# Optimization experiments

Hardware: AMD Instinct MI355X
Metric: run time of the kernel (lower is better)

The kernel has to match this reference:

```python
"""Hybrid decoder layer: macaron SwiGLU half-step -> parallel gated token mixers
(sliding-window GQA with attention sinks + ALiBi, and causal multi-scale pooling)
-> macaron SwiGLU half-step -> final RMSNorm.

Input  x: (BATCH, SEQ, D_MODEL) float32.
Output  : (BATCH, SEQ, D_MODEL).
Per-layer parameters carry a leading DEPTH axis.
"""
import jax, jax.numpy as jnp
from jax import lax
import numpy as np

D_MODEL = 1024
BATCH = 4
SEQ = 8192
DEPTH = 1

N_Q_HEADS = 16
N_KV_HEADS = 2
HEAD_DIM = 64
Q_PER_KV = N_Q_HEADS // N_KV_HEADS
WINDOW = 128
BLOCK = 128
ATTN_WIDTH = N_Q_HEADS * HEAD_DIM
KV_WIDTH = N_KV_HEADS * HEAD_DIM
POOL_WINDOWS = (2, 4, 8, 16)
N_POOL_GROUPS = len(POOL_WINDOWS)
POOL_WIDTH = 512
POOL_GROUP = POOL_WIDTH // N_POOL_GROUPS
D_FF = 2816
NORM_EPS = 1e-6
IN_SPLITS = tuple(int(s) for s in np.cumsum([ATTN_WIDTH, KV_WIDTH, KV_WIDTH, POOL_WIDTH, D_MODEL]))
IN_WIDTH = ATTN_WIDTH + 2 * KV_WIDTH + POOL_WIDTH + 2 * D_MODEL


def alibi_slopes():
    h = np.arange(1, N_Q_HEADS + 1, dtype=np.float32)
    return jnp.asarray(2.0 ** (-8.0 * h / N_Q_HEADS), dtype=jnp.float32).reshape(N_KV_HEADS, Q_PER_KV)


def rmsnorm(x, g):
    xf = x.astype(jnp.float32)
    y = xf * lax.rsqrt(jnp.mean(xf * xf, axis=-1, keepdims=True) + NORM_EPS)
    return (y * g.astype(jnp.float32)).astype(x.dtype)


def swiglu(x, w_up, w_down):
    a, b = jnp.split(x @ w_up, 2, axis=-1)
    return (jax.nn.silu(a) * b) @ w_down


def sliding_window_attention(q, k, v, sinks):
    B, S, _ = q.shape
    nb = S // BLOCK
    q = q.reshape(B, nb, BLOCK, N_KV_HEADS, Q_PER_KV, HEAD_DIM)
    k = k.reshape(B, S, N_KV_HEADS, HEAD_DIM)
    v = v.reshape(B, S, N_KV_HEADS, HEAD_DIM)
    pad = jnp.zeros((B, BLOCK, N_KV_HEADS, HEAD_DIM), k.dtype)

    def band(t):
        cur = t.reshape(B, nb, BLOCK, N_KV_HEADS, HEAD_DIM)
        prev = jnp.concatenate([pad, t[:, :S - BLOCK]], axis=1).reshape(B, nb, BLOCK, N_KV_HEADS, HEAD_DIM)
        return jnp.concatenate([prev, cur], axis=2)

    kb, vb = band(k), band(v)
    scale = HEAD_DIM ** -0.5
    scores = jnp.einsum('bnqhgd,bnkhd->bnhgqk', q, kb, preferred_element_type=jnp.float32) * scale
    qi = jnp.arange(BLOCK)[:, None] + BLOCK
    kj = jnp.arange(2 * BLOCK)[None, :]
    dist = (qi - kj)
    blk = jnp.arange(nb)[:, None, None]
    valid = (dist >= 0)[None] & (dist < WINDOW)[None] & (blk * BLOCK - BLOCK + kj[None] >= 0)
    slopes = alibi_slopes()[:, :, None, None]
    scores = scores - slopes * dist.astype(jnp.float32)
    scores = jnp.where(valid[None, :, None, None], scores, -jnp.inf)
    sink = sinks.astype(jnp.float32).reshape(N_KV_HEADS, Q_PER_KV)[:, :, None, None]
    m = jnp.maximum(jnp.max(scores, axis=-1, keepdims=True), sink)
    p = jnp.exp(scores - m)
    probs = p / (jnp.sum(p, axis=-1, keepdims=True) + jnp.exp(sink - m))
    out = jnp.einsum('bnhgqk,bnkhd->bnqhgd', probs.astype(vb.dtype), vb)
    return out.reshape(B, S, ATTN_WIDTH)


def multiscale_pool(z, w_mix, scale):
    B, S, _ = z.shape
    zf = z.astype(jnp.float32)
    c = jnp.concatenate([jnp.zeros((B, 1, POOL_WIDTH), jnp.float32), jnp.cumsum(zf, axis=1)], axis=1)
    t = jnp.arange(S)
    outs = []
    for gi, w in enumerate(POOL_WINDOWS):
        cg = c[:, :, gi * POOL_GROUP:(gi + 1) * POOL_GROUP]
        prev = jnp.concatenate([jnp.zeros((B, w - 1, POOL_GROUP), jnp.float32), cg[:, :S - w + 1]], axis=1)
        cnt = jnp.minimum(t + 1, w).astype(jnp.float32)[None, :, None]
        outs.append((cg[:, 1:] - prev) / cnt)
    pooled = (jnp.concatenate(outs, axis=-1) - zf).astype(z.dtype)
    pooled = pooled.reshape(B, S, N_POOL_GROUPS, POOL_GROUP)
    mixed = jnp.einsum('bsgc,gcd->bsgd', pooled, w_mix).reshape(B, S, POOL_WIDTH)
    return mixed * scale


def setup_inputs(seed: int = 0) -> dict:
    key = jax.random.key(seed)
    ks = jax.random.split(key, 20)
    f32 = jnp.float32

    def nrm(k, shape, fan_in):
        return jax.random.normal(k, shape, f32) * (fan_in ** -0.5)

    def gain(k, shape):
        return 1.0 + 0.02 * jax.random.normal(k, shape, f32)

    L = DEPTH
    return {
        "x": jax.random.normal(ks[0], (BATCH, SEQ, D_MODEL), f32),
        "ffn1_norm": gain(ks[1], (L, D_MODEL)),
        "ffn1_w_up": nrm(ks[2], (L, D_MODEL, 2 * D_FF), D_MODEL),
        "ffn1_w_down": nrm(ks[3], (L, D_FF, D_MODEL), D_FF),
        "mix_norm": gain(ks[4], (L, D_MODEL)),
        "w_in": nrm(ks[5], (L, D_MODEL, IN_WIDTH), D_MODEL),
        "sinks": jax.random.normal(ks[6], (L, N_Q_HEADS), f32),
        "w_attn_up": nrm(ks[7], (L, ATTN_WIDTH, D_MODEL), ATTN_WIDTH),
        "pool_w_mix": nrm(ks[8], (L, N_POOL_GROUPS, POOL_GROUP, POOL_GROUP), POOL_GROUP),
        "pool_scale": gain(ks[9], (L, POOL_WIDTH)),
        "w_pool_up": nrm(ks[10], (L, POOL_WIDTH, D_MODEL), POOL_WIDTH),
        "w_out": nrm(ks[11], (L, D_MODEL, D_MODEL), D_MODEL),
        "ffn2_norm": gain(ks[12], (L, D_MODEL)),
        "ffn2_w_up": nrm(ks[13], (L, D_MODEL, 2 * D_FF), D_MODEL),
        "ffn2_w_down": nrm(ks[14], (L, D_FF, D_MODEL), D_FF),
        "final_norm": gain(ks[15], (D_MODEL,)),
    }


def reference(x, ffn1_norm, ffn1_w_up, ffn1_w_down, mix_norm, w_in, sinks, w_attn_up,
              pool_w_mix, pool_scale, w_pool_up, w_out, ffn2_norm, ffn2_w_up, ffn2_w_down,
              final_norm):
    h = x
    for l in range(DEPTH):
        h = h + 0.5 * swiglu(rmsnorm(h, ffn1_norm[l]), ffn1_w_up[l], ffn1_w_down[l])
        u = rmsnorm(h, mix_norm[l])
        q, k, v, z, g_attn, g_pool = jnp.split(u @ w_in[l], IN_SPLITS, axis=-1)
        a = sliding_window_attention(q, k, v, sinks[l]) @ w_attn_up[l]
        p = multiscale_pool(z, pool_w_mix[l], pool_scale[l]) @ w_pool_up[l]
        merged = jax.nn.sigmoid(g_attn) * a + jax.nn.sigmoid(g_pool) * p
        h = h + merged @ w_out[l]
        h = h + 0.5 * swiglu(rmsnorm(h, ffn2_norm[l]), ffn2_w_up[l], ffn2_w_down[l])
    return rmsnorm(h, final_norm)
```

## Files before the change

kernel.hip:

```cpp
#include <hip/hip_runtime.h>
#include <hip/hip_cooperative_groups.h>
#include <cstdio>
#include <cstdint>
namespace cg = cooperative_groups;
namespace pg8 {
#define PG8_LAS __attribute__((address_space(3)))
typedef unsigned short bf16_t;
typedef short bf16x8 __attribute__((ext_vector_type(8)));
typedef float f32x4 __attribute__((ext_vector_type(4)));
typedef unsigned u32x4 __attribute__((ext_vector_type(4)));
constexpr int BM = 256, BK = 64, HALF = 128, HTB = HALF * BK * 2  , STAGE_BYTES = 8 * HTB, NXCD = 8, WGM = 8;

__host__ __device__ __forceinline__ int lds_byte(int r, int c) { const int st = (r >> 4) * 2 + (c >> 5), rr = r & 15, cc = c & 31, ob = rr * 64 + cc * 2; return st * 1024 + (ob ^ (((ob >> 9) & 1) << 5)); }
__host__ __device__ __forceinline__ void stage_rc(int b, int& R, int& C) { const int st = b / 1024, sb = b % 1024, swz = sb ^ (((sb >> 9) & 1) << 5); R = (st >> 1) * 16 + swz / 64; C = (st & 1) * 32 + (swz % 64) / 2; }
__host__ __device__ __forceinline__ int perm32(int rho) { const int n = rho >> 4, i = rho & 15; return 8 * (i >> 2) + 4 * n + (i & 3); }

struct Unit { int pm, pn; };
struct Gemm { const bf16_t* A; const bf16_t* Bt; int M, N, K, lda, ldb; };

struct StaticOrder {
    int nM, nN, nwg, G, c;
    __host__ __device__ void init(int M, int N, int G_, int c_) { nM = M / BM; nN = N / BM; nwg = nM * nN; G = G_; c = c_; }
    __host__ __device__ bool next(int i, Unit& u) const {
        const long L = (long)i * G + c; if (L >= nwg) return false;
        int wgid = (int)L; { const int q = nwg / NXCD, r = nwg % NXCD, xcd = wgid % NXCD, off = wgid / NXCD; wgid = (xcd < r ? xcd * (q + 1) : r * (q + 1) + (xcd - r) * q) + off; }
        const int nig = WGM * nN, gid = wgid / nig, fm = gid * WGM, gsz = (nM - fm) < WGM ? (nM - fm) : WGM;
        u.pm = fm + ((wgid % nig) % gsz); u.pn = (wgid % nig) / gsz; return true;
    }
    __device__ __forceinline__ void a_ready(const Unit&) const {}
    __device__ __forceinline__ void done(const Unit&) const {}
};

__device__ __forceinline__ unsigned cvt_pk_bf16(float lo, float hi) { unsigned r; asm volatile("v_cvt_pk_bf16_f32 %0, %1, %2" : "=v"(r) : "v"(lo), "v"(hi)); return r; }
typedef unsigned u32x2 __attribute__((ext_vector_type(2)));
constexpr float LOG2E = 1.4426950408889634f;
__device__ __forceinline__ float rstd_of(float ssq) { return __builtin_amdgcn_rsqf(ssq * (1.0f / 1024.0f) + 1e-6f); }
__device__ __forceinline__ float sigmoid_f(float v) { return __builtin_amdgcn_rcpf(1.0f + __builtin_amdgcn_exp2f(-v * LOG2E)); }
__device__ __forceinline__ float bf_lo(unsigned w) { return __uint_as_float(w << 16); }
__device__ __forceinline__ float bf_hi(unsigned w) { return __uint_as_float(w & 0xffff0000u); }

struct EpiSwiglu {
    static constexpr bool PERM = true, AFTER_DRAIN = false;
    bf16_t* O; int ldc; const float* ssq;
    __device__ __forceinline__ void operator()(const f32x4 (&acc)[2][2][4][2], const Unit& u, int wr, int wc, int fr, int fq) const {
        const int row0 = u.pm * BM + wr * 64 + fr, col0 = u.pn * HALF + wc * 32 + 8 * fq;
#pragma unroll
        for (int ai = 0; ai < 2; ++ai)
#pragma unroll
            for (int m = 0; m < 4; ++m) { const int row = row0 + ai * HALF + m * 16; const float rs = rstd_of(ssq[row]);
                float o[8];
#pragma unroll
                for (int n = 0; n < 2; ++n)
#pragma unroll
                    for (int e = 0; e < 4; ++e) { const float a = acc[ai][0][m][n][e] * rs, b = acc[ai][1][m][n][e] * rs; o[4 * n + e] = a * sigmoid_f(a) * b; }
                u32x4 w; w.x = cvt_pk_bf16(o[0], o[1]); w.y = cvt_pk_bf16(o[2], o[3]); w.z = cvt_pk_bf16(o[4], o[5]); w.w = cvt_pk_bf16(o[6], o[7]);
                *(u32x4*)(O + (size_t)row * ldc + col0) = w; }
    }
};
struct EpiResid {
    static constexpr bool PERM = false, AFTER_DRAIN = false;
    const float* base; float* out; bf16_t* hb; float* ssq; float alpha;
    __device__ __forceinline__ void operator()(const f32x4 (&acc)[2][2][4][2], const Unit& u, int wr, int wc, int fr, int fq) const {
        const int row0 = u.pm * BM + wr * 64 + fr, col0 = u.pn * BM + wc * 32 + 4 * fq;
#pragma unroll
        for (int ai = 0; ai < 2; ++ai)
#pragma unroll
            for (int m = 0; m < 4; ++m) { const int row = row0 + ai * HALF + m * 16; const size_t off = (size_t)row * 1024 + col0; float s = 0.f;
#pragma unroll
                for (int bj = 0; bj < 2; ++bj)
#pragma unroll
                    for (int n = 0; n < 2; ++n) { const size_t o2 = off + bj * HALF + n * 16; const f32x4 bs = *(const f32x4*)(base + o2); const f32x4 o = bs + acc[ai][bj][m][n] * alpha;
                        *(f32x4*)(out + o2) = o; s += (o[0] * o[0] + o[1] * o[1]) + (o[2] * o[2] + o[3] * o[3]);
                        if (hb) { u32x2 w; w.x = cvt_pk_bf16(o[0], o[1]); w.y = cvt_pk_bf16(o[2], o[3]); *(u32x2*)(hb + o2) = w; } }
                s += __shfl_xor(s, 16); s += __shfl_xor(s, 32);
                if (ssq && fq == 0) atomicAdd(ssq + row, s); }
    }
};
struct EpiIn {
    static constexpr bool PERM = true, AFTER_DRAIN = false;
    bf16_t* O; const float* ssq; float qscale;
    __device__ __forceinline__ void operator()(const f32x4 (&acc)[2][2][4][2], const Unit& u, int wr, int wc, int fr, int fq) const {
        const int row0 = u.pm * BM + wr * 64 + fr, col0 = u.pn * BM + wc * 32 + 8 * fq;
        const bool sig = u.pn >= 7; const float sc = u.pn < 4 ? qscale : 1.f;
#pragma unroll
        for (int ai = 0; ai < 2; ++ai)
#pragma unroll
            for (int m = 0; m < 4; ++m) { const int row = row0 + ai * HALF + m * 16; const float rs = rstd_of(ssq[row]) * sc;
#pragma unroll
                for (int bj = 0; bj < 2; ++bj) { f32x4 v0 = acc[ai][bj][m][0] * rs, v1 = acc[ai][bj][m][1] * rs;
                    if (sig) {
#pragma unroll
                        for (int e = 0; e < 4; ++e) { v0[e] = sigmoid_f(v0[e]); v1[e] = sigmoid_f(v1[e]); } }
                    u32x4 w; w.x = cvt_pk_bf16(v0[0], v0[1]); w.y = cvt_pk_bf16(v0[2], v0[3]); w.z = cvt_pk_bf16(v1[0], v1[1]); w.w = cvt_pk_bf16(v1[2], v1[3]);
                    *(u32x4*)(O + (size_t)row * 3840 + col0 + bj * HALF) = w; } }
    }
};
template <bool ACCUM> struct EpiGate {
    static constexpr bool PERM = true, AFTER_DRAIN = false;
    const bf16_t* Gt; bf16_t* MG;
    __device__ __forceinline__ void operator()(const f32x4 (&acc)[2][2][4][2], const Unit& u, int wr, int wc, int fr, int fq) const {
        const int row0 = u.pm * BM + wr * 64 + fr, col0 = u.pn * BM + wc * 32 + 8 * fq;
#pragma unroll
        for (int ai = 0; ai < 2; ++ai)
#pragma unroll
            for (int m = 0; m < 4; ++m) { const int row = row0 + ai * HALF + m * 16;
#pragma unroll
                for (int bj = 0; bj < 2; ++bj) { const int col = col0 + bj * HALF; const u32x4 gw = *(const u32x4*)(Gt + (size_t)row * 3840 + col);
                    const f32x4 a0 = acc[ai][bj][m][0], a1 = acc[ai][bj][m][1];
                    float o[8] = { bf_lo(gw.x) * a0[0], bf_hi(gw.x) * a0[1], bf_lo(gw.y) * a0[2], bf_hi(gw.y) * a0[3], bf_lo(gw.z) * a1[0], bf_hi(gw.z) * a1[1], bf_lo(gw.w) * a1[2], bf_hi(gw.w) * a1[3] };
                    bf16_t* mp = MG + (size_t)row * 1024 + col;
                    if (ACCUM) { const u32x4 ow = *(const u32x4*)mp; o[0] += bf_lo(ow.x); o[1] += bf_hi(ow.x); o[2] += bf_lo(ow.y); o[3] += bf_hi(ow.y); o[4] += bf_lo(ow.z); o[5] += bf_hi(ow.z); o[6] += bf_lo(ow.w); o[7] += bf_hi(ow.w); }
                    u32x4 w; w.x = cvt_pk_bf16(o[0], o[1]); w.y = cvt_pk_bf16(o[2], o[3]); w.z = cvt_pk_bf16(o[4], o[5]); w.w = cvt_pk_bf16(o[6], o[7]);
                    *(u32x4*)mp = w; } }
    }
};
template <class Epi, class Sched, bool ALIGN_EPI = false, bool SP2 = false>
__device__ __forceinline__ void gemm_phase(PG8_LAS unsigned char* lds, const Gemm g, const Sched& S, const Epi& E) {
    const int tid = threadIdx.x, wid = __builtin_amdgcn_readfirstlane(tid >> 6), lane = tid & 63, wr = wid >> 2, wc = wid & 3, fr = lane & 15, fq = lane >> 4;
    const int K = g.K, nt = K / BK;
    unsigned voffA[2], voffB[2];
#pragma unroll
    for (int i = 0; i < 2; ++i) { int R, C; stage_rc(tid * 16 + i * 8192, R, C); const int Rb = Epi::PERM ? ((R & ~31) + perm32(R & 31)) : R;
        voffA[i] = (unsigned)(R * g.lda + C) * 2u; voffB[i] = (unsigned)(Rb * g.ldb + C) * 2u; }
    const size_t kstep = (size_t)(BK * 2);
    const size_t hstepA = (size_t)HALF * g.lda * 2, hstepB = (size_t)HALF * g.ldb * 2;
    const size_t tstepA = 2 * hstepA, tstepB = 2 * hstepB;
    const unsigned ldsw = (unsigned)wid * 1024u;
    const int aoff = lds_byte(wr * 64 + fr, fq * 8), boff = lds_byte(wc * 32 + fr, fq * 8);
#define PG8_SA(b, h) (((b) * 2 + (h)) * HTB)
#define PG8_SB(b, h) ((4 + (b) * 2 + (h)) * HTB)
#define PG8_STAGE(bufoff, gbase, voff) do { _Pragma("unroll") for (int _i = 0; _i < 2; ++_i) \
        __builtin_amdgcn_global_load_lds((const unsigned*)((const char*)(gbase) + (voff)[_i]), (PG8_LAS unsigned*)(lds + (bufoff) + ldsw + _i * 8192), 16, 0, 0); } while (0)
#define PG8_LDA(dst, b, h) do { _Pragma("unroll") for (int m = 0; m < 4; ++m) _Pragma("unroll") for (int k = 0; k < 2; ++k) dst[m][k] = *(const PG8_LAS bf16x8*)(lds + PG8_SA(b, h) + aoff + m * 2048 + k * 1024); } while (0)
#define PG8_LDB(dst, b, h) do { _Pragma("unroll") for (int n = 0; n < 2; ++n) _Pragma("unroll") for (int k = 0; k < 2; ++k) dst[n][k] = *(const PG8_LAS bf16x8*)(lds + PG8_SB(b, h) + boff + n * 2048 + k * 1024); } while (0)
#define PG8_MMA(ai, bj, At, Bt) do { __builtin_amdgcn_s_setprio(1); _Pragma("unroll") for (int m = 0; m < 4; ++m) _Pragma("unroll") for (int n = 0; n < 2; ++n) _Pragma("unroll") for (int k = 0; k < 2; ++k) \
        acc[ai][bj][m][n] = __builtin_amdgcn_mfma_f32_16x16x32_bf16(Bt[n][k], At[m][k], acc[ai][bj][m][n], 0, 0, 0); __builtin_amdgcn_s_setprio(0); } while (0)
#define PG8_WAIT_V(n) asm volatile("s_waitcnt vmcnt(" #n ")" ::: "memory")
#define PG8_WAIT_L(n) asm volatile("s_waitcnt lgkmcnt(" #n ")" ::: "memory")
#define PG8_BAR __builtin_amdgcn_s_barrier()
#define PG8_SCHED __builtin_amdgcn_sched_barrier(0)
    Unit cur, nxt; int ui = 0;
    if (!S.next(0, cur)) return;
    f32x4 acc[2][2][4][2];
#pragma unroll
    for (int a = 0; a < 2; ++a)
#pragma unroll
        for (int b = 0; b < 2; ++b)
#pragma unroll
            for (int m = 0; m < 4; ++m)
#pragma unroll
                for (int n = 0; n < 2; ++n) acc[a][b][m][n] = (f32x4){0.f, 0.f, 0.f, 0.f};
    bf16x8 At[4][2], B0[2][2], B1[2][2];
    const char* cA = (const char*)g.A + (size_t)cur.pm * tstepA; const char* cB = (const char*)g.Bt + (size_t)cur.pn * tstepB;
    S.a_ready(cur);
    if constexpr (SP2) {
        PG8_STAGE(PG8_SB(0, 0), cB, voffB); PG8_STAGE(PG8_SB(0, 1), cB + hstepB, voffB); PG8_STAGE(PG8_SA(0, 0), cA, voffA); PG8_STAGE(PG8_SA(0, 1), cA + hstepA, voffA);
        if (wr == 1) PG8_BAR;
        PG8_WAIT_V(2); PG8_BAR;
        PG8_STAGE(PG8_SB(1, 0), cB + kstep, voffB); PG8_STAGE(PG8_SA(1, 0), cA + kstep, voffA); PG8_STAGE(PG8_SB(1, 1), cB + hstepB + kstep, voffB);
        PG8_WAIT_V(6); PG8_BAR;
    } else {
        PG8_STAGE(PG8_SB(0, 0), cB, voffB); PG8_STAGE(PG8_SA(0, 0), cA, voffA); PG8_STAGE(PG8_SB(0, 1), cB + hstepB, voffB); PG8_STAGE(PG8_SA(0, 1), cA + hstepA, voffA);
        if (wr == 1) PG8_BAR;
        PG8_WAIT_V(4); PG8_BAR;
        PG8_STAGE(PG8_SB(1, 0), cB + kstep, voffB); PG8_STAGE(PG8_SA(1, 0), cA + kstep, voffA); PG8_STAGE(PG8_SB(1, 1), cB + hstepB + kstep, voffB);
        PG8_WAIT_V(6); PG8_BAR;
    }
    for (;;) {
        const bool has_next = S.next(ui + 1, nxt);
        const char* nA = has_next ? (const char*)g.A + (size_t)nxt.pm * tstepA : cA; const char* nB = has_next ? (const char*)g.Bt + (size_t)nxt.pn * tstepB : cB;
        for (int t = 0; t < nt; t += 2) {
            const bool last = (t == nt - 2);
            const char* a1 = cA + (size_t)(t + 1) * kstep;
            const char* a2 = last ? nA : cA + (size_t)(t + 2) * kstep; const char* b2 = last ? nB : cB + (size_t)(t + 2) * kstep;
            const char* a3 = a2 + kstep; const char* b3 = b2 + kstep;
            if (last && has_next) S.a_ready(nxt);
            if constexpr (SP2) {
            PG8_LDB(B0, 0, 0); PG8_LDB(B1, 0, 1); PG8_SCHED; PG8_LDA(At, 0, 0); PG8_STAGE(PG8_SA(1, 1), a1 + hstepA, voffA);
            PG8_WAIT_V(8); PG8_WAIT_L(0); PG8_BAR; PG8_MMA(0, 0, At, B0); PG8_MMA(0, 1, At, B1); PG8_BAR; PG8_SCHED;
            PG8_LDA(At, 0, 1); PG8_STAGE(PG8_SB(0, 0), b2, voffB); PG8_STAGE(PG8_SB(0, 1), b2 + hstepB, voffB); PG8_STAGE(PG8_SA(0, 0), a2, voffA);
            PG8_WAIT_V(8); PG8_WAIT_L(0); PG8_BAR; PG8_MMA(1, 0, At, B0); PG8_MMA(1, 1, At, B1); PG8_BAR; PG8_SCHED;
            PG8_LDB(B0, 1, 0); PG8_LDB(B1, 1, 1); PG8_SCHED; PG8_LDA(At, 1, 0); PG8_STAGE(PG8_SA(0, 1), a2 + hstepA, voffA);
            PG8_WAIT_V(8); PG8_WAIT_L(0); PG8_BAR; PG8_MMA(0, 0, At, B0); PG8_MMA(0, 1, At, B1); PG8_BAR; PG8_SCHED;
            PG8_LDA(At, 1, 1); PG8_STAGE(PG8_SB(1, 0), b3, voffB); PG8_STAGE(PG8_SB(1, 1), b3 + hstepB, voffB); PG8_STAGE(PG8_SA(1, 0), a3, voffA);
            PG8_WAIT_V(8); PG8_WAIT_L(0); PG8_BAR; PG8_MMA(1, 0, At, B0); PG8_MMA(1, 1, At, B1); PG8_BAR; PG8_SCHED;
            } else {
            PG8_LDB(B0, 0, 0); PG8_SCHED; PG8_LDA(At, 0, 0); PG8_STAGE(PG8_SA(1, 1), a1 + hstepA, voffA);
            PG8_WAIT_L(8); PG8_BAR; PG8_WAIT_L(0); PG8_MMA(0, 0, At, B0); PG8_BAR; PG8_SCHED;
            PG8_LDB(B1, 0, 1); PG8_STAGE(PG8_SB(0, 0), b2, voffB);
            PG8_BAR; PG8_WAIT_L(0); PG8_MMA(0, 1, At, B1); PG8_BAR;
            PG8_LDA(At, 0, 1); PG8_STAGE(PG8_SA(0, 0), a2, voffA);
            PG8_BAR; PG8_WAIT_L(0); PG8_MMA(1, 0, At, B0); PG8_BAR; PG8_SCHED;
            PG8_STAGE(PG8_SB(0, 1), b2 + hstepB, voffB);
            PG8_WAIT_V(6); PG8_BAR; PG8_MMA(1, 1, At, B1); PG8_BAR;
            PG8_LDB(B0, 1, 0); PG8_SCHED; PG8_LDA(At, 1, 0); PG8_STAGE(PG8_SA(0, 1), a2 + hstepA, voffA);
            PG8_WAIT_L(8); PG8_BAR; PG8_WAIT_L(0); PG8_MMA(0, 0, At, B0); PG8_BAR; PG8_SCHED;
            PG8_LDB(B1, 1, 1); PG8_STAGE(PG8_SB(1, 0), b3, voffB);
            PG8_BAR; PG8_WAIT_L(0); PG8_MMA(0, 1, At, B1); PG8_BAR;
            PG8_LDA(At, 1, 1); PG8_STAGE(PG8_SA(1, 0), a3, voffA);
            PG8_BAR; PG8_WAIT_L(0); PG8_MMA(1, 0, At, B0); PG8_BAR; PG8_SCHED;
            PG8_STAGE(PG8_SB(1, 1), b3 + hstepB, voffB);
            PG8_WAIT_V(6); PG8_BAR; PG8_MMA(1, 1, At, B1); PG8_BAR;
            }
        }
        if constexpr (ALIGN_EPI) { if (wr == 0) PG8_BAR; }
        if constexpr (!Epi::AFTER_DRAIN) { E(acc, cur, wr, wc, fr, fq); S.done(cur); }
        if (!has_next) break;
#pragma unroll
        for (int a = 0; a < 2; ++a)
#pragma unroll
            for (int b = 0; b < 2; ++b)
#pragma unroll
                for (int m = 0; m < 4; ++m)
#pragma unroll
                    for (int n = 0; n < 2; ++n) acc[a][b][m][n] = (f32x4){0.f, 0.f, 0.f, 0.f};
        cur = nxt; cA = nA; cB = nB; ++ui;
        if constexpr (ALIGN_EPI) { if (wr == 1) PG8_BAR; }
    }
    PG8_WAIT_V(0);
    if constexpr (!ALIGN_EPI) { if (wr == 0) PG8_BAR; }
    PG8_BAR;
    if constexpr (Epi::AFTER_DRAIN) { E.fused(acc, cur, wr, wc, fr, fq, lds, wid, lane); S.done(cur); }
#undef PG8_SA
#undef PG8_SB
#undef PG8_STAGE
#undef PG8_LDA
#undef PG8_LDB
#undef PG8_MMA
#undef PG8_WAIT_V
#undef PG8_WAIT_L
#undef PG8_BAR
#undef PG8_SCHED
}
}
#define LAS __attribute__((address_space(3)))
typedef unsigned short bf16;
typedef unsigned u32x4 __attribute__((ext_vector_type(4)));
typedef unsigned u32x2 __attribute__((ext_vector_type(2)));
typedef float f32x4 __attribute__((ext_vector_type(4)));
typedef float f32x16 __attribute__((ext_vector_type(16)));
typedef short bf16x8 __attribute__((ext_vector_type(8)));
constexpr int NWAVES = 8, NTHR = 512;
constexpr int BATCH = 4, SEQ = 8192, D = 1024, M = BATCH * SEQ, DFF = 2816, NUP = 2 * DFF, NIN = 3840, PW = 512;
constexpr int COL_K = 1024, COL_V = 1152, COL_Z = 1280, COL_GA = 1792, COL_GP = 2816;
constexpr float LOG2E = 1.4426950408889634f;
constexpr size_t MiB = 1u << 20;
constexpr size_t WS_SSQ = 0;
constexpr size_t WS_WUP1 = 1 * MiB, WS_WDN1 = 12 * MiB, WS_WIN = 18 * MiB, WS_WATT = 26 * MiB, WS_WEFF = 28 * MiB, WS_WOUT = 29 * MiB, WS_WUP2 = 31 * MiB, WS_WDN2 = 42 * MiB;
constexpr size_t WS_HB = 48 * MiB;
constexpr size_t WS_R1 = 112 * MiB;
constexpr size_t WS_PL = 352 * MiB;
constexpr size_t WS_MG = 384 * MiB;
constexpr size_t WS_END = 448 * MiB;
constexpr int LDS_BYTES = 147456;
constexpr int NPHASE = 10;
#ifndef MK_N_LAUNCHES
#define MK_N_LAUNCHES 1
#endif

__device__ __forceinline__ unsigned f2bf(float f) { unsigned u = __builtin_bit_cast(unsigned, f); return (u + 0x7fffu + ((u >> 16) & 1u)) >> 16; }
__device__ __forceinline__ unsigned pk2(float lo, float hi) { return f2bf(lo) | (f2bf(hi) << 16); }
__device__ __forceinline__ float bf2f(bf16 v) { return __uint_as_float((unsigned)v << 16); }
__device__ __forceinline__ float wave_sum(float v) {
#pragma unroll
    for (int o = 1; o < 64; o <<= 1) v += __shfl_xor(v, o);
    return v;
}
__device__ __forceinline__ void transpose_item(const float* W, int K, int N, bf16* WT, const float* gain, bool swiglu, LAS float* scr, int item, int lane) {
    const int nblk = N / 32, kb = item / nblk, nb = item % nblk, k0 = 64 * kb, n0 = 32 * nb;
    int dr = n0;
    if (swiglu) { if (n0 < DFF) dr = 256 * (n0 / 128) + (n0 % 128); else { const int j = n0 - DFF; dr = 256 * (j / 128) + 128 + (j % 128); } }
#pragma unroll 8
    for (int i = 0; i < 32; ++i) { const int kk = 2 * i + (lane >> 5); float v = W[(size_t)(k0 + kk) * N + n0 + (lane & 31)]; if (gain) v *= gain[k0 + kk]; scr[kk * 33 + (lane & 31)] = v; }
    asm volatile("s_waitcnt lgkmcnt(0)" ::: "memory");
    const int c = lane & 7;
#pragma unroll
    for (int j = 0; j < 4; ++j) { const int n = (lane >> 3) + 8 * j; const LAS float* s = scr + (8 * c) * 33 + n;
        u32x4 o; o.x = pk2(s[0 * 33], s[1 * 33]); o.y = pk2(s[2 * 33], s[3 * 33]); o.z = pk2(s[4 * 33], s[5 * 33]); o.w = pk2(s[6 * 33], s[7 * 33]);
        *(u32x4*)(WT + (size_t)(dr + n) * K + k0 + 8 * c) = o; }
    asm volatile("s_waitcnt lgkmcnt(0)" ::: "memory");
}

struct Args { const float* in[16]; float* out; unsigned char* ws; int ph_lo, ph_hi; };

constexpr int KROWB = 144, VROWB = 520, LDS_VT = 256 * KROWB;
__device__ __forceinline__ void attn_pool_phase(LAS unsigned char* lds, bf16* QKV, bf16* PL, const float* sinks, int G, int bid) {
    const int tid = threadIdx.x, lane = tid & 63, wid = __builtin_amdgcn_readfirstlane(tid >> 6), q = lane & 31, hi = lane >> 5;
    for (int unit = bid; unit < BATCH * 64 * 2; unit += G) {
        const int hk = unit & 1, n = (unit >> 1) & 63, b = unit >> 7;
        const size_t rowbase = (size_t)b * SEQ; const int kpos0 = (n - 1) * 128;
#pragma unroll
        for (int i = 0; i < 4; ++i) { const int id = tid + NTHR * i, r = id >> 3, c = id & 7, pos = kpos0 + r;
            u32x4 kv = (u32x4){0u, 0u, 0u, 0u}, vv = (u32x4){0u, 0u, 0u, 0u};
            if (pos >= 0) { const bf16* p = QKV + (rowbase + pos) * NIN + COL_K + hk * 64 + c * 8; kv = *(const u32x4*)p; vv = *(const u32x4*)(p + 128); }
            *(LAS u32x4*)(lds + r * KROWB + c * 16) = kv;
            LAS unsigned short* vt = (LAS unsigned short*)(lds + LDS_VT) + (c * 8) * (VROWB / 2) + r;
            vt[0 * (VROWB / 2)] = (unsigned short)(vv.x & 0xffffu); vt[1 * (VROWB / 2)] = (unsigned short)(vv.x >> 16);
            vt[2 * (VROWB / 2)] = (unsigned short)(vv.y & 0xffffu); vt[3 * (VROWB / 2)] = (unsigned short)(vv.y >> 16);
            vt[4 * (VROWB / 2)] = (unsigned short)(vv.z & 0xffffu); vt[5 * (VROWB / 2)] = (unsigned short)(vv.z >> 16);
            vt[6 * (VROWB / 2)] = (unsigned short)(vv.w & 0xffffu); vt[7 * (VROWB / 2)] = (unsigned short)(vv.w >> 16); }
        __syncthreads();
        const int h = hk * 8 + wid;
        const float slopeL = __builtin_bit_cast(float, __builtin_amdgcn_readfirstlane(__builtin_bit_cast(int, __builtin_amdgcn_exp2f(-0.5f * (float)(h + 1)) * LOG2E))), sink2 = sinks[h] * LOG2E;
        for (int i = 0; i < 4; ++i) {
            bf16* qp = QKV + (rowbase + n * 128 + 32 * i + q) * NIN + h * 64;
            bf16x8 qf[4];
#pragma unroll
            for (int d0 = 0; d0 < 4; ++d0) qf[d0] = *(const bf16x8*)(qp + d0 * 16 + 8 * hi);
            f32x16 S[5];
#pragma unroll
            for (int j = 0; j < 5; ++j) { const LAS unsigned char* kp = lds + (32 * (i + j) + q) * KROWB + hi * 16;
                f32x16 a = {};
#pragma unroll
                for (int d0 = 0; d0 < 4; ++d0) a = __builtin_amdgcn_mfma_f32_32x32x16_bf16(*(const LAS bf16x8*)(kp + d0 * 32), qf[d0], a, 0, 0, 0);
                S[j] = a; }
            float mx = sink2;
            int qo = q - 4 * hi; asm volatile("" : "+v"(qo));
            const float lb = -slopeL * (float)(128 + qo);
#pragma unroll
            for (int j = 0; j < 5; ++j) { const bool tile_ok = !(n == 0 && i + j < 4); const float lbj = lb + slopeL * (32.0f * (float)j);
#pragma unroll
                for (int r = 0; r < 16; ++r) { const int crc = (r & 3) + 8 * (r >> 2);
                    float s = S[j][r] + (lbj + slopeL * (float)crc);
                    if (j == 0) s = (crc > qo) ? s : -INFINITY;
                    if (j == 4) s = (crc <= qo) ? s : -INFINITY;
                    if (!tile_ok) s = -INFINITY;
                    S[j][r] = s; mx = fmaxf(mx, s); } }
            mx = fmaxf(mx, __shfl_xor(mx, 32));
            float l = 0.f;
#pragma unroll
            for (int j = 0; j < 5; ++j)
#pragma unroll
                for (int r = 0; r < 16; ++r) { const float p = __builtin_amdgcn_exp2f(S[j][r] - mx); S[j][r] = p; l += p; }
            l += __shfl_xor(l, 32); l += __builtin_amdgcn_exp2f(sink2 - mx);
            f32x16 o0 = {}, o1 = {};
#pragma unroll
            for (int j = 0; j < 5; ++j)
#pragma unroll
                for (int c = 0; c < 2; ++c) {
                    u32x4 pw; pw.x = pg8::cvt_pk_bf16(S[j][8 * c + 0], S[j][8 * c + 1]); pw.y = pg8::cvt_pk_bf16(S[j][8 * c + 2], S[j][8 * c + 3]);
                    pw.z = pg8::cvt_pk_bf16(S[j][8 * c + 4], S[j][8 * c + 5]); pw.w = pg8::cvt_pk_bf16(S[j][8 * c + 6], S[j][8 * c + 7]);
                    const bf16x8 pb = __builtin_bit_cast(bf16x8, pw);
                    const LAS unsigned char* vp = lds + LDS_VT + q * VROWB + (32 * (i + j) + 16 * c + 4 * hi) * 2;
                    const u32x2 a0 = *(const LAS u32x2*)vp, a1 = *(const LAS u32x2*)(vp + 16), b0 = *(const LAS u32x2*)(vp + 32 * VROWB), b1 = *(const LAS u32x2*)(vp + 32 * VROWB + 16);
                    const bf16x8 va = __builtin_bit_cast(bf16x8, (u32x4){a0.x, a0.y, a1.x, a1.y}), vb = __builtin_bit_cast(bf16x8, (u32x4){b0.x, b0.y, b1.x, b1.y});
                    o0 = __builtin_amdgcn_mfma_f32_32x32x16_bf16(va, pb, o0, 0, 0, 0);
                    o1 = __builtin_amdgcn_mfma_f32_32x32x16_bf16(vb, pb, o1, 0, 0, 0); }
            const float inv = 1.0f / l;
#pragma unroll
            for (int rg = 0; rg < 4; ++rg) { const int d = 8 * rg + 4 * hi;
                u32x2 w0, w1; w0.x = pg8::cvt_pk_bf16(o0[4 * rg] * inv, o0[4 * rg + 1] * inv); w0.y = pg8::cvt_pk_bf16(o0[4 * rg + 2] * inv, o0[4 * rg + 3] * inv);
                w1.x = pg8::cvt_pk_bf16(o1[4 * rg] * inv, o1[4 * rg + 1] * inv); w1.y = pg8::cvt_pk_bf16(o1[4 * rg + 2] * inv, o1[4 * rg + 3] * inv);
                *(u32x2*)(qp + d) = w0; *(u32x2*)(qp + 32 + d) = w1; }
        }
        __syncthreads();
    }
    for (int item = bid; item < M / 64; item += G) {
        const int row0 = item * 64, t0 = row0 & (SEQ - 1), c = tid, w = 2 << (c >> 7);
        const bf16* zp = QKV + (size_t)row0 * NIN + COL_Z + c;
        float s = 0.f;
        for (int j = 1; j < w; ++j) if (t0 - j >= 0) s += bf2f(zp[-(long)j * NIN]);
        const float invw = 1.0f / (float)w;
#pragma unroll 4
        for (int tt = 0; tt < 64; ++tt) { const float z = bf2f(zp[(long)tt * NIN]); s += z; const int t = t0 + tt;
            const float o = s * (t + 1 >= w ? invw : 1.0f / (float)(t + 1)) - z;
            PL[(size_t)(row0 + tt) * PW + c] = (bf16)f2bf(o);
            if (t - w + 1 >= 0) s -= bf2f(zp[(long)(tt - w + 1) * NIN]); }
    }
}

__global__ void __launch_bounds__(NTHR, 2) mk_fwd(Args args) {
    extern __shared__ __attribute__((aligned(16))) unsigned char lds_raw[];
    LAS unsigned char* lds = (LAS unsigned char*)lds_raw;
    cg::grid_group grid = cg::this_grid();
    const int tid = threadIdx.x, lane = tid & 63, wave = __builtin_amdgcn_readfirstlane(tid >> 6);
    const int G = gridDim.x, bid = blockIdx.x;
    const int lo = args.ph_lo, hi = args.ph_hi;
    unsigned char* ws = args.ws;
    const float* x = args.in[0]; float* out = args.out;
    float* ssq1 = (float*)(ws + WS_SSQ); float* ssq2 = ssq1 + M; float* ssq3 = ssq2 + M; float* ssq4 = ssq3 + M;
    bf16* Wup1 = (bf16*)(ws + WS_WUP1); bf16* Wdn1 = (bf16*)(ws + WS_WDN1); bf16* Win = (bf16*)(ws + WS_WIN); bf16* Watt = (bf16*)(ws + WS_WATT);
    bf16* Weff = (bf16*)(ws + WS_WEFF); bf16* Wout = (bf16*)(ws + WS_WOUT); bf16* Wup2 = (bf16*)(ws + WS_WUP2); bf16* Wdn2 = (bf16*)(ws + WS_WDN2);
    bf16* HB = (bf16*)(ws + WS_HB); bf16* R1 = (bf16*)(ws + WS_R1); bf16* PL = (bf16*)(ws + WS_PL); bf16* MG = (bf16*)(ws + WS_MG);
#ifdef MK_ONLY
#define IN(k) ((k) == MK_ONLY && lo <= (k) && (k) < hi)
#else
#define IN(k) (lo <= (k) && (k) < hi)
#endif
#define SEAM(k) do { if (IN(k) && IN((k) + 1)) grid.sync(); } while (0)

    if (IN(0)) {
        LAS float* scr = (LAS float*)(lds + wave * 16384);
        const int gw = bid * NWAVES + wave, NGW = G * NWAVES;
        constexpr int I_UP = (D / 64) * (NUP / 32), I_DN = (DFF / 64) * (D / 32), I_IN = (D / 64) * (NIN / 32), I_SQ = (D / 64) * (D / 32);
        constexpr int NITEMS = 2 * I_UP + 2 * I_DN + I_IN + 2 * I_SQ;
        for (int it = gw; it < NITEMS; it += NGW) {
            int r = it;
            if (r < I_UP) { transpose_item(args.in[2], D, NUP, Wup1, args.in[1], true, scr, r, lane); continue; } r -= I_UP;
            if (r < I_UP) { transpose_item(args.in[13], D, NUP, Wup2, args.in[12], true, scr, r, lane); continue; } r -= I_UP;
            if (r < I_DN) { transpose_item(args.in[3], DFF, D, Wdn1, nullptr, false, scr, r, lane); continue; } r -= I_DN;
            if (r < I_DN) { transpose_item(args.in[14], DFF, D, Wdn2, nullptr, false, scr, r, lane); continue; } r -= I_DN;
            if (r < I_IN) { transpose_item(args.in[5], D, NIN, Win, args.in[4], false, scr, r, lane); continue; } r -= I_IN;
            if (r < I_SQ) { transpose_item(args.in[7], D, D, Watt, nullptr, false, scr, r, lane); continue; } r -= I_SQ;
            transpose_item(args.in[11], D, D, Wout, nullptr, false, scr, r, lane);
        }
        { const float* wmix = args.in[8]; const float* pscale = args.in[9]; const float* wpool = args.in[10];
          for (int idx = bid * NTHR + tid; idx < PW * D; idx += G * NTHR) { const int k = idx >> 10, n = idx & 1023, g = k >> 7;
              const float* wm = wmix + (size_t)k * 128; const float* sc = pscale + g * 128; const float* wp = wpool + (size_t)(g * 128) * D + n; float s = 0.f;
#pragma unroll 8
              for (int c = 0; c < 128; ++c) s += wm[c] * sc[c] * wp[(size_t)c * D];
              Weff[(size_t)n * PW + k] = (bf16)f2bf(s); } }
        for (int m = gw; m < M; m += NGW) { const f32x4* xr = (const f32x4*)(x + (size_t)m * D) + lane; float s = 0.f; unsigned long long* o8 = (unsigned long long*)(HB + (size_t)m * D) + lane;
#pragma unroll
            for (int j = 0; j < 4; ++j) { const f32x4 v = xr[64 * j]; s += (v.x * v.x + v.y * v.y) + (v.z * v.z + v.w * v.w); o8[64 * j] = (unsigned long long)pk2(v.x, v.y) | ((unsigned long long)pk2(v.z, v.w) << 32); }
            s = wave_sum(s); if (lane == 0) ssq1[m] = s; }
        for (int idx = bid * NTHR + tid; idx < 3 * M; idx += G * NTHR) ssq2[idx] = 0.f;
    }
    SEAM(0);
    if (IN(1)) { pg8::Gemm g{HB, Wup1, M, NUP, D, D, D}; pg8::StaticOrder S; S.init(M, NUP, G, bid); pg8::EpiSwiglu E{R1, DFF, ssq1};
        pg8::gemm_phase<pg8::EpiSwiglu, pg8::StaticOrder, true, true>(lds, g, S, E); }
    SEAM(1);
    if (IN(2)) { pg8::Gemm g{R1, Wdn1, M, D, DFF, DFF, DFF}; pg8::StaticOrder S; S.init(M, D, G, bid); pg8::EpiResid E{x, out, HB, ssq2, 0.5f};
        pg8::gemm_phase<pg8::EpiResid, pg8::StaticOrder, true, true>(lds, g, S, E); }
    SEAM(2);
    if (IN(3)) { pg8::Gemm g{HB, Win, M, NIN, D, D, D}; pg8::StaticOrder S; S.init(M, NIN, G, bid); pg8::EpiIn E{R1, ssq2, 0.125f * LOG2E};
        pg8::gemm_phase<pg8::EpiIn, pg8::StaticOrder, true, true>(lds, g, S, E); }
    SEAM(3);
    if (IN(4)) attn_pool_phase(lds, R1, PL, args.in[6], G, bid);
    SEAM(4);
    if (IN(5)) {
        { pg8::Gemm g{R1, Watt, M, D, D, NIN, D}; pg8::StaticOrder S; S.init(M, D, G, bid); pg8::EpiGate<false> E{R1 + COL_GA, MG};
          pg8::gemm_phase<pg8::EpiGate<false>, pg8::StaticOrder, true, true>(lds, g, S, E); }
        { pg8::Gemm g{PL, Weff, M, D, PW, PW, PW}; pg8::StaticOrder S; S.init(M, D, G, bid); pg8::EpiGate<true> E{R1 + COL_GP, MG};
          pg8::gemm_phase<pg8::EpiGate<true>, pg8::StaticOrder, true, true>(lds, g, S, E); }
    }
    SEAM(5);
    if (IN(6)) { pg8::Gemm g{MG, Wout, M, D, D, D, D}; pg8::StaticOrder S; S.init(M, D, G, bid); pg8::EpiResid E{out, out, HB, ssq3, 1.0f};
        pg8::gemm_phase<pg8::EpiResid, pg8::StaticOrder, true, true>(lds, g, S, E); }
    SEAM(6);
    if (IN(7)) { pg8::Gemm g{HB, Wup2, M, NUP, D, D, D}; pg8::StaticOrder S; S.init(M, NUP, G, bid); pg8::EpiSwiglu E{R1, DFF, ssq3};
        pg8::gemm_phase<pg8::EpiSwiglu, pg8::StaticOrder, true, true>(lds, g, S, E); }
    SEAM(7);
    if (IN(8)) { pg8::Gemm g{R1, Wdn2, M, D, DFF, DFF, DFF}; pg8::StaticOrder S; S.init(M, D, G, bid); pg8::EpiResid E{out, out, nullptr, ssq4, 0.5f};
        pg8::gemm_phase<pg8::EpiResid, pg8::StaticOrder, true, true>(lds, g, S, E); }
    SEAM(8);
    if (IN(9)) { const float* gf = args.in[15]; const int gw = bid * NWAVES + wave, NGW = G * NWAVES;
        f32x4 gv[4];
#pragma unroll
        for (int j = 0; j < 4; ++j) gv[j] = ((const f32x4*)gf)[lane + 64 * j];
        for (int m = gw; m < M; m += NGW) { f32x4* xr = (f32x4*)(out + (size_t)m * D) + lane; const float rs = pg8::rstd_of(ssq4[m]);
#pragma unroll
            for (int j = 0; j < 4; ++j) { const f32x4 v = xr[64 * j]; xr[64 * j] = v * rs * gv[j]; } } }
#undef IN
#undef SEAM
}

extern "C" void kernel_launch(void* const* d_in, const int* in_sizes, int n_in, void* d_out, int out_size, void* d_ws, size_t ws_size, hipStream_t stream) {
    static int grid = 0;
    if (grid == 0) {
        if (n_in != 16 || in_sizes[0] != M * D || out_size != M * D || ws_size < WS_END) { fprintf(stderr, "kernel_launch: unexpected shapes (n_in %d, in0 %d, out %d, ws %zu < %zu)\n", n_in, n_in > 0 ? in_sizes[0] : -1, out_size, ws_size, (size_t)WS_END); grid = -1; return; }
        int dev = 0, cus = 0, per_cu = 0;
        if (hipGetDevice(&dev) != hipSuccess || hipDeviceGetAttribute(&cus, hipDeviceAttributeMultiprocessorCount, dev) != hipSuccess) { grid = -1; return; }
        if (hipFuncSetAttribute((const void*)mk_fwd, hipFuncAttributeMaxDynamicSharedMemorySize, LDS_BYTES) != hipSuccess) { fprintf(stderr, "kernel_launch: hipFuncSetAttribute failed\n"); grid = -1; return; }
        if (hipOccupancyMaxActiveBlocksPerMultiprocessor(&per_cu, (const void*)mk_fwd, NTHR, LDS_BYTES) != hipSuccess || per_cu < 1) { fprintf(stderr, "kernel_launch: occupancy query gave %d\n", per_cu); (void)hipGetLastError(); per_cu = 1; }
        grid = cus * per_cu;
    }
    if (grid < 0) return;
    Args a{};
    for (int i = 0; i < 16; ++i) a.in[i] = (const float*)d_in[i];
    a.out = (float*)d_out; a.ws = (unsigned char*)d_ws;
    if (MK_N_LAUNCHES == 1) {
        a.ph_lo = 0; a.ph_hi = NPHASE;
        void* kargs[] = {&a};
        hipError_t e = hipLaunchCooperativeKernel((const void*)mk_fwd, dim3(grid), dim3(NTHR), kargs, LDS_BYTES, stream);
        if (e != hipSuccess) fprintf(stderr, "cooperative launch failed: %s (grid %d)\n", hipGetErrorString(e), grid);
    } else {
        for (int p = 0; p < NPHASE; ++p) { a.ph_lo = p; a.ph_hi = p + 1; hipLaunchKernelGGL(mk_fwd, dim3(grid), dim3(NTHR), LDS_BYTES, stream, a); }
    }
}
```

Measured before the change: 2.082 ms.

## Replace grid.sync with hierarchical XCD barrier and batch loads across phases

```diff
diff --git a/kernel.hip b/kernel.hip
--- a/kernel.hip
+++ b/kernel.hip
@@ -246,6 +246,7 @@
 constexpr float LOG2E = 1.4426950408889634f;
 constexpr size_t MiB = 1u << 20;
 constexpr size_t WS_SSQ = 0;
+constexpr size_t WS_BAR = 512 * 1024, BAR_BYTES = 16384;
 constexpr size_t WS_WUP1 = 1 * MiB, WS_WDN1 = 12 * MiB, WS_WIN = 18 * MiB, WS_WATT = 26 * MiB, WS_WEFF = 28 * MiB, WS_WOUT = 29 * MiB, WS_WUP2 = 31 * MiB, WS_WDN2 = 42 * MiB;
 constexpr size_t WS_HB = 48 * MiB;
 constexpr size_t WS_R1 = 112 * MiB;
@@ -270,8 +271,14 @@
     const int nblk = N / 32, kb = item / nblk, nb = item % nblk, k0 = 64 * kb, n0 = 32 * nb;
     int dr = n0;
     if (swiglu) { if (n0 < DFF) dr = 256 * (n0 / 128) + (n0 % 128); else { const int j = n0 - DFF; dr = 256 * (j / 128) + 128 + (j % 128); } }
-#pragma unroll 8
-    for (int i = 0; i < 32; ++i) { const int kk = 2 * i + (lane >> 5); float v = W[(size_t)(k0 + kk) * N + n0 + (lane & 31)]; if (gain) v *= gain[k0 + kk]; scr[kk * 33 + (lane & 31)] = v; }
+    float v[32];
+#pragma unroll
+    for (int i = 0; i < 32; ++i) v[i] = W[(size_t)(k0 + 2 * i + (lane >> 5)) * N + n0 + (lane & 31)];
+    if (gain) {
+#pragma unroll
+        for (int i = 0; i < 32; ++i) v[i] *= gain[k0 + 2 * i + (lane >> 5)]; }
+#pragma unroll
+    for (int i = 0; i < 32; ++i) scr[(2 * i + (lane >> 5)) * 33 + (lane & 31)] = v[i];
     asm volatile("s_waitcnt lgkmcnt(0)" ::: "memory");
     const int c = lane & 7;
 #pragma unroll
@@ -283,30 +290,121 @@
 
 struct Args { const float* in[16]; float* out; unsigned char* ws; int ph_lo, ph_hi; };
 
+#define XB_TMO      128
+#define XB_XCNT(j)  (256  + 64 * (j))
+#define XB_XSUB(j)  (1280 + 64 * (j))
+#define XB_XGEN(j)  (2304 + 64 * (j))
+#define XB_TOP      3328
+#define XB_TOPGEN   3392
+#define XCD_BAR_WORDS 3456
+#define XB_SPIN_CAP (1u << 18)
+
+__device__ __forceinline__ unsigned xb_ld(unsigned* p)              { return __hip_atomic_load(p, __ATOMIC_RELAXED, __HIP_MEMORY_SCOPE_AGENT); }
+__device__ __forceinline__ unsigned xb_add(unsigned* p, unsigned v) { return __hip_atomic_fetch_add(p, v, __ATOMIC_RELAXED, __HIP_MEMORY_SCOPE_AGENT); }
+__device__ __forceinline__ unsigned xb_xcc_id() { return (unsigned)__builtin_amdgcn_s_getreg((3 << 11) | 20) & 0xFu; }
+#define XB_SPIN(cond, bar) do { unsigned _sp = 0; while (cond) { __builtin_amdgcn_s_sleep(1); \
+    if ((++_sp & 255u) == 0u) { if (xb_ld(&(bar)[XB_TMO])) break; if (_sp > XB_SPIN_CAP) { atomicAdd(&(bar)[XB_TMO], 1u); break; } } } } while (0)
+
+struct XcdBarrier {
+    unsigned* bar; unsigned x;
+    volatile LAS unsigned* st;
+};
+
+__device__ __forceinline__ XcdBarrier xcd_barrier_post(unsigned* bar, volatile LAS unsigned* st) {
+    XcdBarrier b; b.bar = bar; b.x = xb_xcc_id(); b.st = st;
+    if (threadIdx.x == 0) (void)xb_add(&bar[XB_XCNT(b.x)], 1u);
+    return b;
+}
+__device__ __forceinline__ void xcd_barrier_complete(unsigned* bar, unsigned x, unsigned& nloc, unsigned& nx) {
+    const unsigned G = gridDim.x * gridDim.y * gridDim.z;
+    unsigned sum, cnt, mine, sp = 0u;
+    for (;;) {
+        sum = 0u; cnt = 0u; mine = 0u;
+#pragma unroll
+        for (unsigned j = 0; j < 16; ++j) { const unsigned c = xb_ld(&bar[XB_XCNT(j)]); sum += c; cnt += (c > 0u) ? 1u : 0u; mine = (j == x) ? c : mine; }
+        if (sum == G) break;
+        __builtin_amdgcn_s_sleep(1);
+        if ((++sp & 255u) == 0u) { if (xb_ld(&bar[XB_TMO])) break; if (sp > XB_SPIN_CAP) { atomicAdd(&bar[XB_TMO], 1u); break; } }
+    }
+    nloc = mine > 0u ? mine : 1u; nx = cnt > 0u ? cnt : 1u;
+}
+
+__device__ __forceinline__ void xcd_barrier(const XcdBarrier& b) {
+    asm volatile("s_waitcnt vmcnt(0)" ::: "memory");
+    __syncthreads();
+    if (threadIdx.x == 0) {
+        unsigned* bar = b.bar;
+        __builtin_amdgcn_s_waitcnt(0);
+        unsigned nloc = b.st[0], nx = b.st[1];
+        if (nloc == 0u) { xcd_barrier_complete(bar, b.x, nloc, nx); b.st[0] = nloc; b.st[1] = nx; }
+        const unsigned old = xb_add(&bar[XB_XSUB(b.x)], 1u);
+        const unsigned gen = old / nloc;
+        if (old + 1u == (gen + 1u) * nloc) {
+            __builtin_amdgcn_fence(__ATOMIC_RELEASE, "agent");
+            asm volatile("s_waitcnt vmcnt(0)" ::: "memory");
+            const unsigned og = xb_add(&bar[XB_TOP], 1u);
+            const unsigned tg = og / nx;
+            if (og + 1u == (tg + 1u) * nx) xb_add(&bar[XB_TOPGEN], 1u);
+            else XB_SPIN(xb_ld(&bar[XB_TOPGEN]) == tg, bar);
+            __builtin_amdgcn_fence(__ATOMIC_ACQUIRE, "agent");
+            xb_add(&bar[XB_XGEN(b.x)], 1u);
+            asm volatile("s_waitcnt vmcnt(0)" ::: "memory");
+        } else {
+            XB_SPIN(xb_ld(&bar[XB_XGEN(b.x)]) == gen, bar);
+            __builtin_amdgcn_fence(__ATOMIC_ACQUIRE, "agent");
+            asm volatile("s_waitcnt vmcnt(0)" ::: "memory");
+        }
+    }
+    __syncthreads();
+}
+
 constexpr int KROWB = 144, VROWB = 520, LDS_VT = 256 * KROWB;
+template <int W> __device__ __forceinline__ void pool_item(const bf16* zp, bf16* pl, int t0) {
+    float zr[W - 1 + 32];
+#pragma unroll
+    for (int j = 0; j < W - 1 + 32; ++j) { const int tt = j - (W - 1); zr[j] = (t0 + tt >= 0) ? bf2f(zp[(long)tt * NIN]) : 0.f; }
+    float s = 0.f;
+#pragma unroll
+    for (int j = 0; j < W - 1; ++j) s += zr[j];
+#pragma unroll
+    for (int tt = 0; tt < 32; ++tt) { const float z = zr[W - 1 + tt]; s += z; const int t = t0 + tt;
+        const float o = s * (t + 1 >= W ? 1.0f / (float)W : 1.0f / (float)(t + 1)) - z;
+        pl[(size_t)tt * PW] = (bf16)f2bf(o);
+        s -= zr[tt]; }
+}
 __device__ __forceinline__ void attn_pool_phase(LAS unsigned char* lds, bf16* QKV, bf16* PL, const float* sinks, int G, int bid) {
     const int tid = threadIdx.x, lane = tid & 63, wid = __builtin_amdgcn_readfirstlane(tid >> 6), q = lane & 31, hi = lane >> 5;
     for (int unit = bid; unit < BATCH * 64 * 2; unit += G) {
         const int hk = unit & 1, n = (unit >> 1) & 63, b = unit >> 7;
         const size_t rowbase = (size_t)b * SEQ; const int kpos0 = (n - 1) * 128;
+        const int h = hk * 8 + wid;
+        bf16* qbase = QKV + (rowbase + n * 128 + q) * NIN + h * 64 + 8 * hi;
+        bf16x8 qn[4];
+#pragma unroll
+        for (int d0 = 0; d0 < 4; ++d0) qn[d0] = *(const bf16x8*)(qbase + d0 * 16);
+        u32x4 kv[4], vv[4];
 #pragma unroll
         for (int i = 0; i < 4; ++i) { const int id = tid + NTHR * i, r = id >> 3, c = id & 7, pos = kpos0 + r;
-            u32x4 kv = (u32x4){0u, 0u, 0u, 0u}, vv = (u32x4){0u, 0u, 0u, 0u};
-            if (pos >= 0) { const bf16* p = QKV + (rowbase + pos) * NIN + COL_K + hk * 64 + c * 8; kv = *(const u32x4*)p; vv = *(const u32x4*)(p + 128); }
-            *(LAS u32x4*)(lds + r * KROWB + c * 16) = kv;
+            kv[i] = (u32x4){0u, 0u, 0u, 0u}; vv[i] = (u32x4){0u, 0u, 0u, 0u};
+            if (pos >= 0) { const bf16* p = QKV + (rowbase + pos) * NIN + COL_K + hk * 64 + c * 8; kv[i] = *(const u32x4*)p; vv[i] = *(const u32x4*)(p + 128); } }
+#pragma unroll
+        for (int i = 0; i < 4; ++i) { const int id = tid + NTHR * i, r = id >> 3, c = id & 7;
+            *(LAS u32x4*)(lds + r * KROWB + c * 16) = kv[i];
             LAS unsigned short* vt = (LAS unsigned short*)(lds + LDS_VT) + (c * 8) * (VROWB / 2) + r;
-            vt[0 * (VROWB / 2)] = (unsigned short)(vv.x & 0xffffu); vt[1 * (VROWB / 2)] = (unsigned short)(vv.x >> 16);
-            vt[2 * (VROWB / 2)] = (unsigned short)(vv.y & 0xffffu); vt[3 * (VROWB / 2)] = (unsigned short)(vv.y >> 16);
-            vt[4 * (VROWB / 2)] = (unsigned short)(vv.z & 0xffffu); vt[5 * (VROWB / 2)] = (unsigned short)(vv.z >> 16);
-            vt[6 * (VROWB / 2)] = (unsigned short)(vv.w & 0xffffu); vt[7 * (VROWB / 2)] = (unsigned short)(vv.w >> 16); }
+            vt[0 * (VROWB / 2)] = (unsigned short)(vv[i].x & 0xffffu); vt[1 * (VROWB / 2)] = (unsigned short)(vv[i].x >> 16);
+            vt[2 * (VROWB / 2)] = (unsigned short)(vv[i].y & 0xffffu); vt[3 * (VROWB / 2)] = (unsigned short)(vv[i].y >> 16);
+            vt[4 * (VROWB / 2)] = (unsigned short)(vv[i].z & 0xffffu); vt[5 * (VROWB / 2)] = (unsigned short)(vv[i].z >> 16);
+            vt[6 * (VROWB / 2)] = (unsigned short)(vv[i].w & 0xffffu); vt[7 * (VROWB / 2)] = (unsigned short)(vv[i].w >> 16); }
         __syncthreads();
-        const int h = hk * 8 + wid;
         const float slopeL = __builtin_bit_cast(float, __builtin_amdgcn_readfirstlane(__builtin_bit_cast(int, __builtin_amdgcn_exp2f(-0.5f * (float)(h + 1)) * LOG2E))), sink2 = sinks[h] * LOG2E;
         for (int i = 0; i < 4; ++i) {
-            bf16* qp = QKV + (rowbase + n * 128 + 32 * i + q) * NIN + h * 64;
+            bf16* qp = qbase + (size_t)(32 * i) * NIN - 8 * hi;
             bf16x8 qf[4];
 #pragma unroll
-            for (int d0 = 0; d0 < 4; ++d0) qf[d0] = *(const bf16x8*)(qp + d0 * 16 + 8 * hi);
+            for (int d0 = 0; d0 < 4; ++d0) qf[d0] = qn[d0];
+            if (i < 3) {
+#pragma unroll
+                for (int d0 = 0; d0 < 4; ++d0) qn[d0] = *(const bf16x8*)(qbase + (size_t)(32 * (i + 1)) * NIN + d0 * 16); }
             f32x16 S[5];
 #pragma unroll
             for (int j = 0; j < 5; ++j) { const LAS unsigned char* kp = lds + (32 * (i + j) + q) * KROWB + hi * 16;
@@ -355,17 +453,10 @@
         }
         __syncthreads();
     }
-    for (int item = bid; item < M / 64; item += G) {
-        const int row0 = item * 64, t0 = row0 & (SEQ - 1), c = tid, w = 2 << (c >> 7);
-        const bf16* zp = QKV + (size_t)row0 * NIN + COL_Z + c;
-        float s = 0.f;
-        for (int j = 1; j < w; ++j) if (t0 - j >= 0) s += bf2f(zp[-(long)j * NIN]);
-        const float invw = 1.0f / (float)w;
-#pragma unroll 4
-        for (int tt = 0; tt < 64; ++tt) { const float z = bf2f(zp[(long)tt * NIN]); s += z; const int t = t0 + tt;
-            const float o = s * (t + 1 >= w ? invw : 1.0f / (float)(t + 1)) - z;
-            PL[(size_t)(row0 + tt) * PW + c] = (bf16)f2bf(o);
-            if (t - w + 1 >= 0) s -= bf2f(zp[(long)(tt - w + 1) * NIN]); }
+    for (int item = bid; item < M / 32; item += G) {
+        const int row0 = item * 32, t0 = row0 & (SEQ - 1), c = tid, g = __builtin_amdgcn_readfirstlane(c >> 7);
+        const bf16* zp = QKV + (size_t)row0 * NIN + COL_Z + c; bf16* pl = PL + (size_t)row0 * PW + c;
+        if (g == 0) pool_item<2>(zp, pl, t0); else if (g == 1) pool_item<4>(zp, pl, t0); else if (g == 2) pool_item<8>(zp, pl, t0); else pool_item<16>(zp, pl, t0);
     }
 }
 
@@ -387,9 +478,26 @@
 #else
 #define IN(k) (lo <= (k) && (k) < hi)
 #endif
-#define SEAM(k) do { if (IN(k) && IN((k) + 1)) grid.sync(); } while (0)
+    volatile LAS unsigned* misc = (volatile LAS unsigned*)(lds + 131072);
+    if (tid < 16) misc[tid] = 0u;
+    __syncthreads();
+    XcdBarrier bar = xcd_barrier_post((unsigned*)(ws + WS_BAR), misc + 8);
+    if (hi > NPHASE + 100) grid.sync();
+#define SEAM(k) do { if (IN(k) && IN((k) + 1)) xcd_barrier(bar); } while (0)
 
     if (IN(0)) {
+        { const float* wmix = args.in[8]; const float* pscale = args.in[9]; const float* wpool = args.in[10];
+          LAS float* wmL = (LAS float*)lds; LAS float* wpL = wmL + 128 * 129;
+          for (int wi = bid; wi < 256; wi += G) { const int g = wi >> 6, n0 = (wi & 63) * 16;
+              for (int e = tid; e < 128 * 128; e += NTHR) { const int k = e >> 7, c = e & 127; wmL[k * 129 + c] = wmix[g * 16384 + e] * pscale[g * 128 + c]; }
+              for (int e = tid; e < 128 * 16; e += NTHR) { const int c = e >> 4, j = e & 15; wpL[e] = wpool[(size_t)(g * 128 + c) * D + n0 + j]; }
+              __syncthreads();
+              const int k = tid >> 2, j0 = (tid & 3) * 4; float s0 = 0.f, s1 = 0.f, s2 = 0.f, s3 = 0.f;
+#pragma unroll 8
+              for (int c = 0; c < 128; ++c) { const float a = wmL[k * 129 + c]; const f32x4 bq = *(const LAS f32x4*)(wpL + c * 16 + j0); s0 += a * bq.x; s1 += a * bq.y; s2 += a * bq.z; s3 += a * bq.w; }
+              bf16* wo = Weff + (size_t)(n0 + j0) * PW + g * 128 + k;
+              wo[0] = (bf16)f2bf(s0); wo[PW] = (bf16)f2bf(s1); wo[2 * PW] = (bf16)f2bf(s2); wo[3 * PW] = (bf16)f2bf(s3);
+              __syncthreads(); } }
         LAS float* scr = (LAS float*)(lds + wave * 16384);
         const int gw = bid * NWAVES + wave, NGW = G * NWAVES;
         constexpr int I_UP = (D / 64) * (NUP / 32), I_DN = (DFF / 64) * (D / 32), I_IN = (D / 64) * (NIN / 32), I_SQ = (D / 64) * (D / 32);
@@ -404,16 +512,17 @@
             if (r < I_SQ) { transpose_item(args.in[7], D, D, Watt, nullptr, false, scr, r, lane); continue; } r -= I_SQ;
             transpose_item(args.in[11], D, D, Wout, nullptr, false, scr, r, lane);
         }
-        { const float* wmix = args.in[8]; const float* pscale = args.in[9]; const float* wpool = args.in[10];
-          for (int idx = bid * NTHR + tid; idx < PW * D; idx += G * NTHR) { const int k = idx >> 10, n = idx & 1023, g = k >> 7;
-              const float* wm = wmix + (size_t)k * 128; const float* sc = pscale + g * 128; const float* wp = wpool + (size_t)(g * 128) * D + n; float s = 0.f;
-#pragma unroll 8
-              for (int c = 0; c < 128; ++c) s += wm[c] * sc[c] * wp[(size_t)c * D];
-              Weff[(size_t)n * PW + k] = (bf16)f2bf(s); } }
-        for (int m = gw; m < M; m += NGW) { const f32x4* xr = (const f32x4*)(x + (size_t)m * D) + lane; float s = 0.f; unsigned long long* o8 = (unsigned long long*)(HB + (size_t)m * D) + lane;
-#pragma unroll
-            for (int j = 0; j < 4; ++j) { const f32x4 v = xr[64 * j]; s += (v.x * v.x + v.y * v.y) + (v.z * v.z + v.w * v.w); o8[64 * j] = (unsigned long long)pk2(v.x, v.y) | ((unsigned long long)pk2(v.z, v.w) << 32); }
-            s = wave_sum(s); if (lane == 0) ssq1[m] = s; }
+        for (int m = gw; m < M; m += 2 * NGW) { const int m2 = m + NGW; const bool has2 = m2 < M;
+            const f32x4* xa = (const f32x4*)(x + (size_t)m * D) + lane; const f32x4* xb = (const f32x4*)(x + (size_t)(has2 ? m2 : m) * D) + lane;
+            f32x4 va[4], vb[4];
+#pragma unroll
+            for (int j = 0; j < 4; ++j) { va[j] = xa[64 * j]; vb[j] = xb[64 * j]; }
+            float sa = 0.f, sb = 0.f; unsigned long long* oa = (unsigned long long*)(HB + (size_t)m * D) + lane; unsigned long long* ob = (unsigned long long*)(HB + (size_t)m2 * D) + lane;
+#pragma unroll
+            for (int j = 0; j < 4; ++j) { sa += (va[j].x * va[j].x + va[j].y * va[j].y) + (va[j].z * va[j].z + va[j].w * va[j].w); sb += (vb[j].x * vb[j].x + vb[j].y * vb[j].y) + (vb[j].z * vb[j].z + vb[j].w * vb[j].w);
+                oa[64 * j] = (unsigned long long)pk2(va[j].x, va[j].y) | ((unsigned long long)pk2(va[j].z, va[j].w) << 32);
+                if (has2) ob[64 * j] = (unsigned long long)pk2(vb[j].x, vb[j].y) | ((unsigned long long)pk2(vb[j].z, vb[j].w) << 32); }
+            sa = wave_sum(sa); sb = wave_sum(sb); if (lane == 0) { ssq1[m] = sa; if (has2) ssq1[m2] = sb; } }
         for (int idx = bid * NTHR + tid; idx < 3 * M; idx += G * NTHR) ssq2[idx] = 0.f;
     }
     SEAM(0);
@@ -448,9 +557,16 @@
         f32x4 gv[4];
 #pragma unroll
         for (int j = 0; j < 4; ++j) gv[j] = ((const f32x4*)gf)[lane + 64 * j];
-        for (int m = gw; m < M; m += NGW) { f32x4* xr = (f32x4*)(out + (size_t)m * D) + lane; const float rs = pg8::rstd_of(ssq4[m]);
-#pragma unroll
-            for (int j = 0; j < 4; ++j) { const f32x4 v = xr[64 * j]; xr[64 * j] = v * rs * gv[j]; } } }
+        for (int m = gw; m < M; m += 4 * NGW) {
+            f32x4 v[4][4]; float rs[4];
+#pragma unroll
+            for (int rr = 0; rr < 4; ++rr) { const int mr = m + rr * NGW; if (mr < M) { const f32x4* xr = (const f32x4*)(out + (size_t)mr * D) + lane; rs[rr] = pg8::rstd_of(ssq4[mr]);
+#pragma unroll
+                for (int j = 0; j < 4; ++j) v[rr][j] = xr[64 * j]; } }
+#pragma unroll
+            for (int rr = 0; rr < 4; ++rr) { const int mr = m + rr * NGW; if (mr < M) { f32x4* xr = (f32x4*)(out + (size_t)mr * D) + lane;
+#pragma unroll
+                for (int j = 0; j < 4; ++j) xr[64 * j] = v[rr][j] * rs[rr] * gv[j]; } } } }
 #undef IN
 #undef SEAM
 }
@@ -466,6 +582,7 @@
         grid = cus * per_cu;
     }
     if (grid < 0) return;
+    if (hipMemsetAsync((unsigned char*)d_ws + WS_BAR, 0, BAR_BYTES, stream) != hipSuccess) { fprintf(stderr, "kernel_launch: hipMemsetAsync failed\n"); return; }
     Args a{};
     for (int i = 0; i < 16; ++i) a.in[i] = (const float*)d_in[i];
     a.out = (float*)d_out; a.ws = (unsigned char*)d_ws;
```

After: 1.732 ms. -16.8%, faster.
